# Performance work log

Hardware: AMD Instinct MI355X
Metric: run time of the kernel (lower is better)

Reference implementation:

```python
"""Hybrid bidirectional encoder trunk (2 interleaved layers) applied to two request groups with shared weights.

Layer i uses token mixer (i mod 2): mixer 0 is a bidirectional RWKV-7 time mixer, mixer 1 is grouped 2-D Fourier (FNet) mixing followed by a linear map.
Every layer is followed by a gated MLP with a centred depthwise convolution (width 3) over positions.
Pre-RMSNorm before each sub-layer, plain residual adds, one final RMSNorm. 16 learned meta tokens are prepended and dropped from the outputs.

Inputs:  x_prompt (BATCH, SEQ, D_MODEL), x_sample (DEC_BATCH, DEC_SEQ, D_MODEL), plus weights.
Outputs: (y_prompt (BATCH, SEQ, D_MODEL), y_sample (DEC_BATCH, DEC_SEQ, D_MODEL)).
"""
import jax, jax.numpy as jnp
from jax import lax

D_MODEL = 1024
BATCH = 32
SEQ = 2048
DEPTH = 2
DEC_BATCH = 16
DEC_SEQ = 4096

N_META = 16
N_MIXERS = 2
N_RWKV = (DEPTH + 1) // 2
N_FNET = DEPTH // 2
HEAD_SIZE = 64
N_HEADS = D_MODEL // HEAD_SIZE
DECAY_LORA = 64
AAA_LORA = 64
GATE_LORA = 160
N_MU = 6
FNET_GROUPS = 8
FNET_GROUP_DIM = D_MODEL // FNET_GROUPS
D_FF = 2816
CONV_WIDTH = 3
RMS_EPS = 1e-6
GN_EPS = 64e-5


def rmsnorm(x, g):
    xf = x.astype(jnp.float32)
    y = xf * lax.rsqrt(jnp.mean(xf * xf, axis=-1, keepdims=True) + RMS_EPS)
    return (y * g.astype(jnp.float32)).astype(x.dtype)


def split_heads(z):
    return z.reshape(z.shape[:-1] + (N_HEADS, HEAD_SIZE))


def _wkv_step(S, inp):
    r, decay, k, v, avec, b = inp
    sa = jnp.einsum('bhij,bhj->bhi', S, avec)
    S = S * decay[..., None, :] + sa[..., :, None] * b[..., None, :] + v[..., :, None] * k[..., None, :]
    out = jnp.einsum('bhij,bhj->bhi', S, r)
    return S, out


def wkv_scan(r, decay, k, v, avec, b, reverse):
    B, T, H, N = r.shape
    xs = tuple(jnp.moveaxis(z, 1, 0) for z in (r, decay, k, v, avec, b))
    S0 = jnp.zeros((B, H, N, N), jnp.float32)
    _, out = lax.scan(_wkv_step, S0, xs, reverse=reverse)
    return jnp.moveaxis(out, 0, 1)


def rwkv7_time_mix(h, mu, w_rkv, w0, w1, w2, a0, a1, a2, g1, g2, k_k, k_a, r_k, gn_w, gn_b, w_o):
    B, T, D = h.shape
    f32 = jnp.float32
    hp = jnp.pad(h, ((0, 0), (1, 1), (0, 0)))
    xx = 0.5 * (hp[:, :-2] + hp[:, 2:]) - h
    xr, xw, xk, xv, xa, xg = [h + xx * mu[i] for i in range(N_MU)]
    r = xr @ w_rkv[0]
    k = xk @ w_rkv[1]
    v = xv @ w_rkv[2]
    g = jax.nn.sigmoid(xg @ g1) @ g2
    w_lin = w0[:, None, None, :] + jnp.einsum('zbtr,zrd->zbtd', jnp.tanh(jnp.einsum('btd,zdr->zbtr', xw, w1)), w2)
    w_log = -jax.nn.softplus(-w_lin.astype(f32)) - 0.5
    decay = jnp.exp(-jnp.exp(w_log))
    a = jax.nn.sigmoid((a0[:, None, None, :] + jnp.einsum('zbtr,zrd->zbtd', jnp.einsum('btd,zdr->zbtr', xa, a1), a2)).astype(f32))
    rf = split_heads(r.astype(f32))
    vf = split_heads(v.astype(f32))
    kf = k.astype(f32)
    kk = split_heads(kf * k_k.astype(f32))
    kk = kk / jnp.maximum(jnp.sqrt(jnp.sum(kk * kk, axis=-1, keepdims=True)), 1e-12)
    k_dir = split_heads(kf[None] * (1.0 + (a - 1.0) * k_a.astype(f32)))
    b_dir = kk[None] * split_heads(a)
    decay_h = split_heads(decay)
    o_fwd = wkv_scan(rf, decay_h[0], k_dir[0], vf, -kk, b_dir[0], reverse=False)
    o_bwd = wkv_scan(rf, decay_h[1], k_dir[1], vf, -kk, b_dir[1], reverse=True)
    o = o_fwd + o_bwd
    mean = jnp.mean(o, axis=-1, keepdims=True)
    var = jnp.mean(jnp.square(o - mean), axis=-1, keepdims=True)
    o = ((o - mean) * lax.rsqrt(var + GN_EPS)).reshape(B, T, D) * gn_w.astype(f32) + gn_b.astype(f32)
    bonus = jnp.sum(jnp.sum(rf[None] * k_dir * r_k.astype(f32), axis=-1, keepdims=True), axis=0)
    o = o + (bonus * vf).reshape(B, T, D)
    return (o.astype(h.dtype) * g) @ w_o


def fourier_mix(h, w_f):
    B, T, D = h.shape
    hg = h.astype(jnp.float32).reshape(B, T, FNET_GROUPS, FNET_GROUP_DIM)
    f = jnp.fft.fftn(hg, axes=(1, 3), norm='ortho').real
    return f.reshape(B, T, D).astype(h.dtype) @ w_f


def conv_glu_ffn(h, w_in, conv_w, conv_b, w_out):
    u = h @ w_in
    act_in, lin = u[..., :D_FF], u[..., D_FF:]
    p = jnp.pad(act_in, ((0, 0), (1, 1), (0, 0)))
    c = p[:, :-2] * conv_w[0] + p[:, 1:-1] * conv_w[1] + p[:, 2:] * conv_w[2] + conv_b
    return (jax.nn.silu(c) * lin) @ w_out


def trunk(x, meta_tokens, norm_mix, norm_ffn, norm_final,
          rwkv_mu, rwkv_w_rkv, rwkv_w0, rwkv_w1, rwkv_w2, rwkv_a0, rwkv_a1, rwkv_a2,
          rwkv_g1, rwkv_g2, rwkv_k_k, rwkv_k_a, rwkv_r_k, rwkv_gn_w, rwkv_gn_b, rwkv_w_o,
          fnet_w_o, ffn_w_in, ffn_conv_w, ffn_conv_b, ffn_w_out):
    B = x.shape[0]
    meta = jnp.broadcast_to(meta_tokens.astype(x.dtype)[None], (B, N_META, D_MODEL))
    h = jnp.concatenate([meta, x], axis=1)
    for i in range(DEPTH):
        hn = rmsnorm(h, norm_mix[i])
        j = i // N_MIXERS
        if i % N_MIXERS == 0:
            h = h + rwkv7_time_mix(hn, rwkv_mu[j], rwkv_w_rkv[j], rwkv_w0[j], rwkv_w1[j], rwkv_w2[j],
                                   rwkv_a0[j], rwkv_a1[j], rwkv_a2[j], rwkv_g1[j], rwkv_g2[j],
                                   rwkv_k_k[j], rwkv_k_a[j], rwkv_r_k[j], rwkv_gn_w[j], rwkv_gn_b[j], rwkv_w_o[j])
        else:
            h = h + fourier_mix(hn, fnet_w_o[j])
        h = h + conv_glu_ffn(rmsnorm(h, norm_ffn[i]), ffn_w_in[i], ffn_conv_w[i], ffn_conv_b[i], ffn_w_out[i])
    return rmsnorm(h, norm_final)[:, N_META:]


def setup_inputs(seed: int = 0) -> dict:
    key = jax.random.key(seed)
    ks = jax.random.split(key, 32)
    nrm = jax.random.normal
    D = D_MODEL
    return {
        'x_prompt': nrm(ks[0], (BATCH, SEQ, D), jnp.float32),
        'x_sample': nrm(ks[1], (DEC_BATCH, DEC_SEQ, D), jnp.float32),
        'meta_tokens': nrm(ks[2], (N_META, D), jnp.float32),
        'norm_mix': 1.0 + 0.02 * nrm(ks[3], (DEPTH, D), jnp.float32),
        'norm_ffn': 1.0 + 0.02 * nrm(ks[4], (DEPTH, D), jnp.float32),
        'norm_final': 1.0 + 0.02 * nrm(ks[5], (D,), jnp.float32),
        'rwkv_mu': jax.random.uniform(ks[6], (N_RWKV, N_MU, D), jnp.float32),
        'rwkv_w_rkv': nrm(ks[7], (N_RWKV, 3, D, D), jnp.float32) * D ** -0.5,
        'rwkv_w0': jax.random.uniform(ks[8], (N_RWKV, 2, D), jnp.float32, -5.0, 1.0),
        'rwkv_w1': nrm(ks[9], (N_RWKV, 2, D, DECAY_LORA), jnp.float32) * D ** -0.5,
        'rwkv_w2': nrm(ks[10], (N_RWKV, 2, DECAY_LORA, D), jnp.float32) * 0.1 * DECAY_LORA ** -0.5,
        'rwkv_a0': 0.5 * nrm(ks[11], (N_RWKV, 2, D), jnp.float32),
        'rwkv_a1': nrm(ks[12], (N_RWKV, 2, D, AAA_LORA), jnp.float32) * D ** -0.5,
        'rwkv_a2': nrm(ks[13], (N_RWKV, 2, AAA_LORA, D), jnp.float32) * 0.1 * AAA_LORA ** -0.5,
        'rwkv_g1': nrm(ks[14], (N_RWKV, D, GATE_LORA), jnp.float32) * D ** -0.5,
        'rwkv_g2': nrm(ks[15], (N_RWKV, GATE_LORA, D), jnp.float32) * GATE_LORA ** -0.5,
        'rwkv_k_k': 0.85 + 0.02 * nrm(ks[16], (N_RWKV, D), jnp.float32),
        'rwkv_k_a': 1.0 + 0.02 * nrm(ks[17], (N_RWKV, D), jnp.float32),
        'rwkv_r_k': 0.1 * nrm(ks[18], (N_RWKV, N_HEADS, HEAD_SIZE), jnp.float32),
        'rwkv_gn_w': 1.0 + 0.02 * nrm(ks[19], (N_RWKV, D), jnp.float32),
        'rwkv_gn_b': 0.02 * nrm(ks[20], (N_RWKV, D), jnp.float32),
        'rwkv_w_o': nrm(ks[21], (N_RWKV, D, D), jnp.float32) * D ** -0.5,
        'fnet_w_o': nrm(ks[22], (N_FNET, D, D), jnp.float32) * D ** -0.5,
        'ffn_w_in': nrm(ks[23], (DEPTH, D, 2 * D_FF), jnp.float32) * D ** -0.5,
        'ffn_conv_w': nrm(ks[24], (DEPTH, CONV_WIDTH, D_FF), jnp.float32) * CONV_WIDTH ** -0.5,
        'ffn_conv_b': 0.02 * nrm(ks[25], (DEPTH, D_FF), jnp.float32),
        'ffn_w_out': nrm(ks[26], (DEPTH, D_FF, D), jnp.float32) * D_FF ** -0.5,
    }


def reference(x_prompt, x_sample, meta_tokens, norm_mix, norm_ffn, norm_final,
              rwkv_mu, rwkv_w_rkv, rwkv_w0, rwkv_w1, rwkv_w2, rwkv_a0, rwkv_a1, rwkv_a2,
              rwkv_g1, rwkv_g2, rwkv_k_k, rwkv_k_a, rwkv_r_k, rwkv_gn_w, rwkv_gn_b, rwkv_w_o,
              fnet_w_o, ffn_w_in, ffn_conv_w, ffn_conv_b, ffn_w_out):
    y_prompt = trunk(x_prompt, meta_tokens, norm_mix, norm_ffn, norm_final,
                     rwkv_mu, rwkv_w_rkv, rwkv_w0, rwkv_w1, rwkv_w2, rwkv_a0, rwkv_a1, rwkv_a2,
                     rwkv_g1, rwkv_g2, rwkv_k_k, rwkv_k_a, rwkv_r_k, rwkv_gn_w, rwkv_gn_b, rwkv_w_o,
                     fnet_w_o, ffn_w_in, ffn_conv_w, ffn_conv_b, ffn_w_out)
    y_sample = trunk(x_sample, meta_tokens, norm_mix, norm_ffn, norm_final,
                     rwkv_mu, rwkv_w_rkv, rwkv_w0, rwkv_w1, rwkv_w2, rwkv_a0, rwkv_a1, rwkv_a2,
                     rwkv_g1, rwkv_g2, rwkv_k_k, rwkv_k_a, rwkv_r_k, rwkv_gn_w, rwkv_gn_b, rwkv_w_o,
                     fnet_w_o, ffn_w_in, ffn_conv_w, ffn_conv_b, ffn_w_out)
    return (y_prompt, y_sample)
```

## Files before the change

kernel.hip:

```cpp
#include <hip/hip_runtime.h>
#include <hip/hip_cooperative_groups.h>
#include <cstdio>
namespace cg = cooperative_groups;

#ifndef MK_PER_PHASE
#define MK_PER_PHASE 0
#endif

#define LAS __attribute__((address_space(3)))
typedef unsigned short bf16_t;
typedef short bf16x8 __attribute__((ext_vector_type(8)));
typedef float f32x4 __attribute__((ext_vector_type(4)));
typedef unsigned u32x4 __attribute__((ext_vector_type(4)));
typedef unsigned u32x2 __attribute__((ext_vector_type(2)));
typedef float f32x2 __attribute__((ext_vector_type(2)));
typedef const __attribute__((address_space(4))) unsigned* cptr;

constexpr int D = 1024, DFF = 2816, NMETA = 16;
constexpr int RP = 33024;
constexpr int MT = RP / 256;
constexpr size_t SLOT = (size_t)RP * D * 2;
constexpr int NSLOT = 13;
constexpr size_t O_WRKV = NSLOT * SLOT;
constexpr size_t O_G1 = O_WRKV + (size_t)3072 * 1024 * 2;
constexpr size_t O_W1 = O_G1 + (size_t)256 * 1024 * 2;
constexpr size_t O_A1 = O_W1 + (size_t)256 * 1024 * 2;
constexpr size_t O_L2 = O_A1 + (size_t)256 * 1024 * 2;
constexpr size_t O_G2 = O_L2 + (size_t)4096 * 256 * 2;
constexpr size_t O_WO = O_G2 + (size_t)1024 * 256 * 2;
constexpr size_t O_WF = O_WO + (size_t)1024 * 1024 * 2;
constexpr size_t O_WIN = O_WF + (size_t)1024 * 1024 * 2;
constexpr size_t O_WOUT = O_WIN + (size_t)2 * 5632 * 1024 * 2;
constexpr size_t O_CHD = O_WOUT + (size_t)2 * 1024 * 2816 * 2;
constexpr int TP_P = 1088, TP_S = 2112, MP_P = 2304, MP_S = 4352;
constexpr size_t O_DFTP = O_CHD + (size_t)2048 * 1024 * 2;
constexpr size_t O_DFTS = O_DFTP + (size_t)MP_P * 2 * TP_P * 2;
constexpr size_t O_SS = O_DFTS + (size_t)MP_S * 2 * TP_S * 2;
constexpr size_t O_RSTD = O_SS + (size_t)3 * 16 * RP * 4;
constexpr size_t O_BONUS = O_RSTD + (size_t)3 * RP * 4;
constexpr size_t O_BAR = O_BONUS + (size_t)RP * 16 * 4;
constexpr size_t WS_END = O_BAR + 16384;

struct Params { const float* in[27]; float* out; unsigned char* ws; };
struct Ctx { int g, T, nseq, R, Tp, tm; const float* x; float* y; };

__device__ __forceinline__ Ctx get_ctx(const Params& p, int g) {
    Ctx c; c.g = g;
    if (g < 2) { c.T = 2064; c.nseq = 16; c.Tp = TP_P; c.tm = 9; c.x = p.in[0] + (size_t)g * 16 * 2048 * 1024; c.y = p.out + (size_t)g * 16 * 2048 * 1024; }
    else { c.T = 4112; c.nseq = 8; c.Tp = TP_S; c.tm = 17; c.x = p.in[1] + (size_t)(g - 2) * 8 * 4096 * 1024; c.y = p.out + (size_t)32 * 2048 * 1024 + (size_t)(g - 2) * 8 * 4096 * 1024; }
    c.R = c.nseq * c.T; return c;
}
__device__ __forceinline__ int ltid() { int t = threadIdx.x; asm volatile("" : "+v"(t)); return t; }
__device__ __forceinline__ unsigned char* slot(const Params& p, int i) { return p.ws + (size_t)i * SLOT; }

__device__ __forceinline__ unsigned pk2(float lo, float hi) { unsigned r; asm volatile("v_cvt_pk_bf16_f32 %0, %1, %2" : "=v"(r) : "v"(lo), "v"(hi)); return r; }
__device__ __forceinline__ float bflo(unsigned u) { return __uint_as_float(u << 16); }
__device__ __forceinline__ float bfhi(unsigned u) { return __uint_as_float(u & 0xffff0000u); }
__device__ __forceinline__ float wave_sum(float v) {
#pragma unroll
    for (int o = 1; o < 64; o <<= 1) v += __shfl_xor(v, o);
    return v;
}
__device__ __forceinline__ float sigmoidf_(float x) { return 1.f / (1.f + __expf(-x)); }
__device__ __forceinline__ void unpack16(const u32x4 a, const u32x4 b, float (&v)[16]) {
#pragma unroll
    for (int i = 0; i < 4; ++i) { v[2 * i] = bflo(a[i]); v[2 * i + 1] = bfhi(a[i]); v[8 + 2 * i] = bflo(b[i]); v[8 + 2 * i + 1] = bfhi(b[i]); }
}
__device__ __forceinline__ void load16bf(const unsigned char* base, size_t elem, float (&v)[16]) {
    const u32x4* q = (const u32x4*)(base + elem * 2); unpack16(q[0], q[1], v);
}
__device__ __forceinline__ void store16bf(unsigned char* base, size_t elem, const float (&v)[16]) {
    u32x4 a, b;
#pragma unroll
    for (int i = 0; i < 4; ++i) { a[i] = pk2(v[2 * i], v[2 * i + 1]); b[i] = pk2(v[8 + 2 * i], v[8 + 2 * i + 1]); }
    u32x4* q = (u32x4*)(base + elem * 2); q[0] = a; q[1] = b;
}
__device__ __forceinline__ void load16f(const float* src, float (&v)[16]) {
#pragma unroll
    for (int j = 0; j < 4; ++j) { f32x4 t = ((const f32x4*)src)[j]; v[4 * j] = t[0]; v[4 * j + 1] = t[1]; v[4 * j + 2] = t[2]; v[4 * j + 3] = t[3]; }
}

constexpr int BM = 256, BK = 64, HALF = 128, HTB = HALF * BK * 2, STAGE_BYTES = 8 * HTB;
// ... 4 lines not shown
enum { K_L1 = 0, K_L2, K_RES, K_U, K_CH, K_TD };
struct Unit { const char* A; const char* B; int pm, pn, job, s; };
struct GemmPh {
    int kind, nunits, lda, ldb, K, G, c;
    const char* A; const char* B;
    unsigned char* O; float* ss; const float* ssin; int ldo;
};

__device__ __forceinline__ bool next_unit(const GemmPh& P, const Params& p, const Ctx& cx, int i, Unit& u) {
    const long Lg = (long)i * P.G + P.c; if (Lg >= P.nunits) return false;
    const int L = (int)Lg; u.s = 0; u.job = 0;
    if (P.kind == K_L1) {
        const int pm = L / 15, jn = L % 15; int job, pn;
        if (jn < 12) { job = jn >> 2; pn = jn & 3; } else { job = 3 + (jn - 12); pn = 0; }
        const int aslot = job == 0 ? 1 : job == 1 ? 3 : job == 2 ? 4 : job == 3 ? 6 : job == 4 ? 2 : 5;
        u.A = (const char*)slot(p, aslot) + (size_t)pm * 256 * 2048;
        const size_t boff = job < 3 ? O_WRKV + ((size_t)job * 1024 + pn * 256) * 2048 : job == 3 ? O_G1 : job == 4 ? O_W1 : O_A1;
        u.B = (const char*)p.ws + boff; u.pm = pm; u.pn = pn; u.job = job;
    } else if (P.kind == K_L2) {
        const int pm = L / 20, jn = L % 20; const int job = jn < 16 ? 0 : 1, pn = jn < 16 ? jn : jn - 16;
        u.A = (const char*)slot(p, 10) + (job == 0 ? (size_t)RP * 512 : 0) + (size_t)pm * 256 * 512;
        u.B = (const char*)p.ws + (job == 0 ? O_L2 : O_G2) + (size_t)pn * 256 * 512; u.pm = pm; u.pn = pn; u.job = job;
    } else if (P.kind == K_RES) {
        const int pm = L >> 2, pn = L & 3;
        u.A = P.A + (size_t)pm * 256 * P.lda * 2; u.B = P.B + (size_t)pn * 256 * P.ldb * 2; u.pm = pm; u.pn = pn;
    } else if (P.kind == K_U) {
        const int pm = L / 22, pn = L % 22;
        u.A = P.A + (size_t)pm * 256 * 2048; u.B = P.B + (size_t)pn * 256 * 2048; u.pm = pm; u.pn = pn;
    } else if (P.kind == K_CH) {
        const int pn = L >> 3, pm = L & 7;
        u.A = P.A + (size_t)pm * 256 * 2048 + (pm & 3) * 512; u.B = (const char*)slot(p, pm < 4 ? 5 : 6) + (size_t)pn * 256 * 2048 + (pm & 3) * 512; u.pm = pm; u.pn = pn;
    } else {
        const int per = cx.tm * 4, s = L / per, rem = L % per, pm = rem >> 2, pn = rem & 3;
        u.A = P.A + (size_t)pm * 256 * P.lda * 2; u.B = P.B + ((size_t)s * 1024 + pn * 256) * P.ldb * 2; u.pm = pm; u.pn = pn; u.s = s;
    }
    return true;
}

__device__ __forceinline__ void st8(unsigned char* ptr, const f32x4 a, const f32x4 b) {
    u32x4 o; o[0] = pk2(a[0], a[1]); o[1] = pk2(a[2], a[3]); o[2] = pk2(b[0], b[1]); o[3] = pk2(b[2], b[3]); *(u32x4*)ptr = o;
}
__device__ __forceinline__ float decaymap(float w) {
    const float e = 0.6065306597f / (1.f + __expf(-w)); return __expf(-e) - 1.f;
}
__device__ __forceinline__ float act_apply(int act, float x) {
    if (act == 1) return 1.f / (1.f + __expf(-x));
    if (act == 2) return 1.f - 2.f / (__expf(2.f * x) + 1.f);
    if (act == 3) return decaymap(x);
    return x;
}

__device__ __forceinline__ float rstd16(const float* ss, int r) {
    float s = 0.f;
#pragma unroll
    for (int i = 0; i < 16; ++i) s += ss[(size_t)i * RP + r];
    return rsqrtf(s * (1.f / 1024.f) + 1e-6f);
}
__device__ __forceinline__ void epilogue(const GemmPh& P, const Params& p, const Ctx& cx, const f32x4 (&acc)[2][2][4][2], const Unit& u, int wr, int wc, int fr, int fq) {
    const int rbase = u.pm * 256 + wr * 64 + fr, cbase = u.pn * 256 + wc * 32 + 8 * fq;
    if (P.kind == K_L1 || P.kind == K_L2) {
        unsigned char* O; int ldo = 1024, coff = 0, act = 0, cvalid = 1 << 30; const float* bias = nullptr;
        if (P.kind == K_L1) {
            if (u.job < 3) { O = slot(p, 7 + u.job); }
            else if (u.job == 3) { O = slot(p, 10); ldo = 256; act = 1; }
            else if (u.job == 4) { O = slot(p, 10) + (size_t)RP * 512; ldo = 256; act = 2; cvalid = 128; }
            else { O = slot(p, 10) + (size_t)RP * 512; ldo = 256; coff = 128; cvalid = 128; }
        } else {
// ... 19 lines not shown
        unsigned char* H = P.O;
#pragma unroll
        for (int ai = 0; ai < 2; ++ai)
#pragma unroll
            for (int m = 0; m < 4; ++m) { if ((m & 1) == 0) __builtin_amdgcn_sched_barrier(0); const int r = rbase + ai * 128 + m * 16; float sq = 0.f;
#pragma unroll
                for (int bj = 0; bj < 2; ++bj) { unsigned char* ptr = H + ((size_t)r * 1024 + cbase + bj * 128) * 2;
                    const u32x4 old = *(const u32x4*)ptr; u32x4 o; const f32x4 a0 = acc[ai][bj][m][0], a1 = acc[ai][bj][m][1];
                    o[0] = pk2(bflo(old[0]) + a0[0], bfhi(old[0]) + a0[1]); o[1] = pk2(bflo(old[1]) + a0[2], bfhi(old[1]) + a0[3]);
                    o[2] = pk2(bflo(old[2]) + a1[0], bfhi(old[2]) + a1[1]); o[3] = pk2(bflo(old[3]) + a1[2], bfhi(old[3]) + a1[3]);
#pragma unroll
                    for (int i = 0; i < 4; ++i) { const float rl = bflo(o[i]), rh = bfhi(o[i]); sq += rl * rl + rh * rh; }
                    *(u32x4*)ptr = o; }
                if (P.ss) { sq += __shfl_xor(sq, 16); sq += __shfl_xor(sq, 32); if (fq == 0) P.ss[(size_t)(u.pn * 4 + wc) * RP + r] = sq; } }
    } else if (P.kind == K_U) {
#pragma unroll
        for (int ai = 0; ai < 2; ++ai)
#pragma unroll
            for (int m = 0; m < 4; ++m) { if ((m & 1) == 0) __builtin_amdgcn_sched_barrier(0); const int r = rbase + ai * 128 + m * 16; const float rs = P.ssin[r];
#pragma unroll
                for (int bj = 0; bj < 2; ++bj) st8(P.O + ((size_t)r * 5632 + cbase + bj * 128) * 2, acc[ai][bj][m][0] * rs, acc[ai][bj][m][1] * rs); }
    } else if (P.kind == K_CH) {
#pragma unroll
        for (int bj = 0; bj < 2; ++bj) { const int n0 = cbase + bj * 128; const int s = n0 / cx.Tp, t = n0 - s * cx.Tp;
#pragma unroll
            for (int ai = 0; ai < 2; ++ai)
#pragma unroll
                for (int m = 0; m < 4; ++m) { if ((m & 1) == 0) __builtin_amdgcn_sched_barrier(0); const int rr = rbase + ai * 128 + m * 16; const int cs = rr >> 10, ch = rr & 1023;
                    st8(P.O + ((((size_t)s * 1024 + ch) * 2 + cs) * cx.Tp + t) * 2, acc[ai][bj][m][0], acc[ai][bj][m][1]); } }
    } else {
#pragma unroll
        for (int ai = 0; ai < 2; ++ai)
#pragma unroll
            for (int m = 0; m < 4; ++m) { if ((m & 1) == 0) __builtin_amdgcn_sched_barrier(0); const int k = rbase + ai * 128 + m * 16; const size_t row = (size_t)u.s * cx.T + k;
#pragma unroll
                for (int bj = 0; bj < 2; ++bj) if (k < cx.T) st8(P.O + (row * 1024 + cbase + bj * 128) * 2, acc[ai][bj][m][0], acc[ai][bj][m][1]); }
    }
}

template <int KIND> __device__ __forceinline__ void gemm_phase(LAS unsigned char* lds, GemmPh P, const Params& p, const Ctx& cx) {
    P.kind = KIND;
    const int tid = ltid(), wid = __builtin_amdgcn_readfirstlane(tid >> 6), lane = tid & 63, wr = wid >> 2, wc = wid & 3, fr = lane & 15, fq = lane >> 4;
    const int nt = P.K / BK;
    unsigned voffA[2], voffB[2];
#pragma unroll
    for (int i = 0; i < 2; ++i) { int R, C; stage_rc(tid * 16 + i * 8192, R, C); const int Rb = (R & ~31) + perm32(R & 31);
        voffA[i] = (unsigned)(R * P.lda + C) * 2u; voffB[i] = (unsigned)(Rb * P.ldb + C) * 2u; }
    const size_t kstep = (size_t)(BK * 2);
    const size_t hstepA = (size_t)HALF * P.lda * 2, hstepB = (size_t)HALF * P.ldb * 2;
    const unsigned ldsw = (unsigned)wid * 1024u;
    const int aoff = lds_byte(wr * 64 + fr, fq * 8), boff = lds_byte(wc * 32 + fr, fq * 8);
#define PG8_SA(b, h) (((b) * 2 + (h)) * HTB)
#define PG8_SB(b, h) ((4 + (b) * 2 + (h)) * HTB)
#define PG8_STAGE(bufoff, gbase, voff) do { _Pragma("unroll") for (int _i = 0; _i < 2; ++_i) \
        __builtin_amdgcn_global_load_lds((const unsigned*)((const char*)(gbase) + (voff)[_i]), (LAS unsigned*)(lds + (bufoff) + ldsw + _i * 8192), 16, 0, 0); } while (0)
#define PG8_LDA(dst, b, h) do { _Pragma("unroll") for (int m = 0; m < 4; ++m) _Pragma("unroll") for (int k = 0; k < 2; ++k) dst[m][k] = *(const LAS bf16x8*)(lds + PG8_SA(b, h) + aoff + m * 2048 + k * 1024); } while (0)
#define PG8_LDB(dst, b, h) do { _Pragma("unroll") for (int n = 0; n < 2; ++n) _Pragma("unroll") for (int k = 0; k < 2; ++k) dst[n][k] = *(const LAS bf16x8*)(lds + PG8_SB(b, h) + boff + n * 2048 + k * 1024); } while (0)
#define PG8_MMA(ai, bj, At, Bt) do { __builtin_amdgcn_s_setprio(1); _Pragma("unroll") for (int m = 0; m < 4; ++m) _Pragma("unroll") for (int n = 0; n < 2; ++n) _Pragma("unroll") for (int k = 0; k < 2; ++k) \
        acc[ai][bj][m][n] = __builtin_amdgcn_mfma_f32_16x16x32_bf16(Bt[n][k], At[m][k], acc[ai][bj][m][n], 0, 0, 0); __builtin_amdgcn_s_setprio(0); } while (0)
#define PG8_WAIT_V(n) asm volatile("s_waitcnt vmcnt(" #n ")" ::: "memory")
#define PG8_WAIT_L(n) asm volatile("s_waitcnt lgkmcnt(" #n ")" ::: "memory")
#define PG8_BAR __builtin_amdgcn_s_barrier()
#define PG8_SCHED __builtin_amdgcn_sched_barrier(0)
    Unit cur, nxt; int ui = 0;
    if (!next_unit(P, p, cx, 0, cur)) return;
    f32x4 acc[2][2][4][2];
#pragma unroll
// ... 164 lines not shown
            ea_load_row(p, c, s, pos0 + i + 1, lane, nx);
            if (i < 15) ea_store_row(slot(p, 0), row0 + i + 1, lane, nx);
            ea_norm(nx, nw);
            float xx[16], o[16];
#pragma unroll
            for (int e = 0; e < 16; ++e) xx[e] = 0.5f * (prev[e] + nx[e]) - cur[e];
            for (int m = 0; m < 6; ++m) {
#pragma unroll
                for (int j = 0; j < 4; ++j) { const f32x4 t = *(const f32x4*)(p.in[6] + m * D + j * 256 + lane * 4);
#pragma unroll
                    for (int e = 0; e < 4; ++e) o[4 * j + e] = cur[4 * j + e] + xx[4 * j + e] * t[e]; }
                ea_store_row(slot(p, 1 + m), row0 + i, lane, o); }
#pragma unroll
            for (int e = 0; e < 16; ++e) { prev[e] = cur[e]; cur[e] = nx[e]; }
        }
    }
}

__device__ __forceinline__ void phase_prescan(const Params& p, const Ctx& c) {
    const int wave = __builtin_amdgcn_readfirstlane(ltid() >> 6), lane = ltid() & 63;
    const int gw = blockIdx.x * 8 + wave, NW = gridDim.x * 8; const int ch0 = lane * 16;
    float kkw[16], kaw[16], rkw[16];
    load16f(p.in[16] + ch0, kkw); load16f(p.in[17] + ch0, kaw); load16f(p.in[18] + ch0, rkw);
    float* bonus = (float*)(p.ws + O_BONUS);
    for (int row = gw; row < c.R; row += NW) {
        const size_t e = (size_t)row * 1024 + ch0;
        float k[16], a0[16], a1[16], r[16];
        load16bf(slot(p, 8), e, k); load16bf(slot(p, 3), e, a0); load16bf(slot(p, 4), e, a1); load16bf(slot(p, 7), e, r);
        float kk[16], n2 = 0.f;
#pragma unroll
        for (int i = 0; i < 16; ++i) { kk[i] = k[i] * kkw[i]; n2 += kk[i] * kk[i]; }
        n2 += __shfl_xor(n2, 1); n2 += __shfl_xor(n2, 2);
        const float inv = 1.f / fmaxf(sqrtf(n2), 1e-12f);
        float kd0[16], kd1[16], bon = 0.f;
#pragma unroll
        for (int i = 0; i < 16; ++i) { kk[i] *= inv; kd0[i] = k[i] * (1.f + (a0[i] - 1.f) * kaw[i]); kd1[i] = k[i] * (1.f + (a1[i] - 1.f) * kaw[i]);
            bon += r[i] * (kd0[i] + kd1[i]) * rkw[i]; a0[i] *= kk[i]; a1[i] *= kk[i]; }
        bon += __shfl_xor(bon, 1); bon += __shfl_xor(bon, 2);
        if ((lane & 3) == 0) bonus[(size_t)row * 16 + (lane >> 2)] = bon;
        store16bf(slot(p, 8), e, kk); store16bf(slot(p, 3), e, a0); store16bf(slot(p, 4), e, a1);
        store16bf(slot(p, 6), e, kd0); store16bf(slot(p, 10), e, kd1);
    }
}

__device__ __forceinline__ float half_sum(float x) {
    const unsigned a = __float_as_uint(x); auto r = __builtin_amdgcn_permlane32_swap(a, a, false, false);
    return __uint_as_float(r[0]) + __uint_as_float(r[1]);
}
__device__ __forceinline__ float ldbf(const unsigned char* base, int idx) { return __uint_as_float(((unsigned)((const bf16_t*)base)[idx]) << 16); }
__device__ __forceinline__ float quarter_sum(float x) {
    const unsigned a = __float_as_uint(x); auto r = __builtin_amdgcn_permlane16_swap(a, a, false, false);
    return half_sum(__uint_as_float(r[0]) + __uint_as_float(r[1]));
}
template <int RPL, int JP, int RING>
__device__ __forceinline__ void scan_items(LAS unsigned char* lds, const Params& p, const Ctx& c) {
    constexpr int LR = 64 / JP, NJ = 64 / JP, ROWS = LR * RPL, WPS = 64 / ROWS, NQ = NJ / 4, BQ = RPL == 2 ? 1 : 2, NB = NQ / BQ;
    const int tid = ltid(); const int wave = __builtin_amdgcn_readfirstlane(tid >> 6), lane = tid & 63;
    const int nitem = c.nseq * 32 * WPS; const int lr = lane % LR, jp = lane / LR;
    LAS float* wb = (LAS float*)(lds + wave * 16384);
    LAS float* oring = wb + 1024;
    for (int w = blockIdx.x + gridDim.x * wave; w < nitem; w += gridDim.x * 8) {
        const int q = w / WPS, rq = w % WPS; const int dir = q & 1, hh = (q >> 1) & 15, s = q >> 5;
        const size_t e0 = (size_t)s * c.T * 1024 + hh * 64;
        const unsigned char* Rb = slot(p, 7) + e0 * 2; const unsigned char* Kkb = slot(p, 8) + e0 * 2; const unsigned char* Vb = slot(p, 9) + e0 * 2;
        const unsigned char* Ngb = slot(p, 1 + dir) + e0 * 2; const unsigned char* Bdb = slot(p, 3 + dir) + e0 * 2;
        const unsigned char* Kdb = slot(p, dir ? 10 : 6) + e0 * 2; unsigned char* Ob = slot(p, 11 + dir) + e0 * 2;
        const int vrow0 = rq * ROWS + lr;
        const int step = dir ? -2048 : 2048; const long ro0 = dir ? (long)(c.T - 1) * 2048 : 0;
        f32x2 S2[RPL][NJ / 2];
#pragma unroll
        for (int a_ = 0; a_ < RPL; ++a_)
#pragma unroll
            for (int j = 0; j < NJ / 2; ++j) S2[a_][j] = (f32x2){0.f, 0.f};
        float xr[RING][5 + RPL];
#define SCAN_LD(dst, tt) do { const int _t = (tt) < c.T ? (tt) : c.T - 1; const long _r = ro0 + (long)_t * step; \
            dst[0] = ldbf(Kkb + _r, lane); dst[1] = ldbf(Ngb + _r, lane); dst[2] = ldbf(Bdb + _r, lane); dst[3] = ldbf(Kdb + _r, lane); dst[4] = ldbf(Rb + _r, lane); \
            _Pragma("unroll") for (int _a = 0; _a < RPL; ++_a) dst[5 + _a] = ldbf(Vb + _r, vrow0 + _a * LR); } while (0)
#define SCAN_RD4(dst, base, jj) do { _Pragma("unroll") for (int _h = 0; _h < BQ; ++_h) { dst[4 * _h] = ((const LAS f32x4*)((base) + 64))[(jj) + _h]; dst[4 * _h + 1] = ((const LAS f32x4*)((base) + 128))[(jj) + _h]; \
            dst[4 * _h + 2] = ((const LAS f32x4*)((base) + 192))[(jj) + _h]; dst[4 * _h + 3] = ((const LAS f32x4*)((base) + 256))[(jj) + _h]; } } while (0)
        float vi[RPL];
        { float x[5 + RPL]; SCAN_LD(x, 0); wb[lane] = x[0]; wb[64 + lane] = x[1]; wb[128 + lane] = x[2]; wb[192 + lane] = x[3]; wb[256 + lane] = x[4];
#pragma unroll
          for (int a_ = 0; a_ < RPL; ++a_) vi[a_] = x[5 + a_]; }
#pragma unroll
        for (int k = 1; k < RING; ++k) SCAN_LD(xr[k], k);
        SCAN_LD(xr[0], RING);
        f32x4 kq[NQ];
#pragma unroll
        for (int j = 0; j < NQ; ++j) kq[j] = ((const LAS f32x4*)(wb + jp * NJ))[j];
        int fstart = 0;
        for (int tb = 0; tb < c.T; tb += RING) {
#pragma unroll
            for (int k = 0; k < RING; ++k) {
                const int t = tb + k;
                const LAS float* sb = wb + (k & 1) * 512 + jp * NJ; LAS float* sn = wb + ((k + 1) & 1) * 512;
                f32x4 PQ[2][4 * BQ];
                SCAN_RD4(PQ[0], sb, 0);
                __builtin_amdgcn_sched_barrier(0);
                float sa[RPL];
#pragma unroll
                for (int a_ = 0; a_ < RPL; ++a_) { f32x2 a0 = (f32x2){0.f, 0.f}, a1 = (f32x2){0.f, 0.f};
#pragma unroll
                    for (int j = 0; j < NQ; ++j) { a0 = __builtin_elementwise_fma(S2[a_][2 * j], (f32x2){kq[j][0], kq[j][1]}, a0); a1 = __builtin_elementwise_fma(S2[a_][2 * j + 1], (f32x2){kq[j][2], kq[j][3]}, a1); }
                    sa[a_] = (a0[0] + a0[1]) + (a1[0] + a1[1]); }
                float (&xs)[5 + RPL] = xr[(k + 1) % RING];
                sn[lane] = xs[0]; sn[64 + lane] = xs[1]; sn[128 + lane] = xs[2]; sn[192 + lane] = xs[3]; sn[256 + lane] = xs[4];
                float vcur[RPL];
#pragma unroll
                for (int a_ = 0; a_ < RPL; ++a_) { vcur[a_] = vi[a_]; vi[a_] = xs[5 + a_]; }
                SCAN_LD(xs, t + 1 + RING);
                f32x2 sa2[RPL], v2[RPL], oa0[RPL], oa1[RPL];
#pragma unroll
                for (int a_ = 0; a_ < RPL; ++a_) { const float sr = -(JP == 2 ? half_sum(sa[a_]) : quarter_sum(sa[a_])); sa2[a_] = (f32x2){sr, sr}; v2[a_] = (f32x2){vcur[a_], vcur[a_]};
                    oa0[a_] = (f32x2){0.f, 0.f}; oa1[a_] = (f32x2){0.f, 0.f}; }
#pragma unroll
                for (int b_ = 0; b_ < NB; ++b_) {
                    if (b_ + 1 < NB) { SCAN_RD4(PQ[(b_ + 1) & 1], sb, BQ * (b_ + 1)); }
                    else {
#pragma unroll
                        for (int j = 0; j < NQ; ++j) kq[j] = ((const LAS f32x4*)(sn + jp * NJ))[j];
                    }
                    __builtin_amdgcn_sched_barrier(0);
#pragma unroll
                    for (int h_ = 0; h_ < BQ; ++h_) { const f32x4 g4 = PQ[b_ & 1][4 * h_], b4 = PQ[b_ & 1][4 * h_ + 1], d4 = PQ[b_ & 1][4 * h_ + 2], r4 = PQ[b_ & 1][4 * h_ + 3]; const int j_ = 2 * (BQ * b_ + h_);
#pragma unroll
                        for (int a_ = 0; a_ < RPL; ++a_) { f32x2 s0 = S2[a_][j_], s1 = S2[a_][j_ + 1];
                            s0 = __builtin_elementwise_fma(s0, (f32x2){g4[0], g4[1]}, s0); s1 = __builtin_elementwise_fma(s1, (f32x2){g4[2], g4[3]}, s1);
                            s0 = __builtin_elementwise_fma(sa2[a_], (f32x2){b4[0], b4[1]}, s0); s1 = __builtin_elementwise_fma(sa2[a_], (f32x2){b4[2], b4[3]}, s1);
                            s0 = __builtin_elementwise_fma(v2[a_], (f32x2){d4[0], d4[1]}, s0); s1 = __builtin_elementwise_fma(v2[a_], (f32x2){d4[2], d4[3]}, s1);
                            S2[a_][j_] = s0; S2[a_][j_ + 1] = s1;
                            oa0[a_] = __builtin_elementwise_fma(s0, (f32x2){r4[0], r4[1]}, oa0[a_]); oa1[a_] = __builtin_elementwise_fma(s1, (f32x2){r4[2], r4[3]}, oa1[a_]); } }
                    __builtin_amdgcn_sched_barrier(0);
                }
#pragma unroll
                for (int a_ = 0; a_ < RPL; ++a_) { const float os_ = (oa0[a_][0] + oa0[a_][1]) + (oa1[a_][0] + oa1[a_][1]); const float ov = JP == 2 ? half_sum(os_) : quarter_sum(os_);
                    if (jp == 0) oring[(t & 63) * ROWS + a_ * LR + lr] = ov; }
            }
            const int tend = tb + RING, nfl = tend - fstart;
            if (nfl == 64 || tend >= c.T) {
// ... 8 lines not shown
}
__device__ __forceinline__ void phase_scan(LAS unsigned char* lds, const Params& p, const Ctx& c) {
    if (c.g < 2) scan_items<1, 2, 8>(lds, p, c); else scan_items<1, 4, 8>(lds, p, c);
}

__device__ __forceinline__ void phase_postscan(const Params& p, const Ctx& c) {
    const int wave = __builtin_amdgcn_readfirstlane(ltid() >> 6), lane = ltid() & 63;
    const int gw = blockIdx.x * 8 + wave, NW = gridDim.x * 8; const int ch0 = lane * 16;
    float gw_[16], gb_[16]; load16f(p.in[19] + ch0, gw_); load16f(p.in[20] + ch0, gb_);
    const float* bonus = (const float*)(p.ws + O_BONUS);
    for (int row = gw; row < c.R; row += NW) {
        const size_t e = (size_t)row * 1024 + ch0;
        float of[16], ob[16], v[16], g[16];
        load16bf(slot(p, 11), e, of); load16bf(slot(p, 12), e, ob); load16bf(slot(p, 9), e, v); load16bf(slot(p, 5), e, g);
        float sum = 0.f;
#pragma unroll
        for (int i = 0; i < 16; ++i) { of[i] += ob[i]; sum += of[i]; }
        sum += __shfl_xor(sum, 1); sum += __shfl_xor(sum, 2); const float mean = sum * (1.f / 64.f);
        float var = 0.f;
#pragma unroll
        for (int i = 0; i < 16; ++i) { of[i] -= mean; var += of[i] * of[i]; }
        var += __shfl_xor(var, 1); var += __shfl_xor(var, 2); const float rs = rsqrtf(var * (1.f / 64.f) + 64e-5f);
        const float bon = bonus[(size_t)row * 16 + (lane >> 2)];
#pragma unroll
        for (int i = 0; i < 16; ++i) of[i] = (of[i] * rs * gw_[i] + gb_[i] + bon * v[i]) * g[i];
        store16bf(slot(p, 1), e, of);
    }
}

__device__ __forceinline__ void phase_glu(const Params& p, const Ctx& c, int layer) {
    const size_t gt = (size_t)blockIdx.x * 512 + ltid(), NT = (size_t)gridDim.x * 512;
    const unsigned char* U = slot(p, 1); unsigned char* Aout = slot(p, 7);
    const float* cw = p.in[24] + (size_t)layer * 3 * DFF; const float* cb = p.in[25] + (size_t)layer * DFF;
    const size_t nitem = (size_t)c.R * 352;
    for (size_t it = gt; it < nitem; it += NT) {
        const int row = (int)(it / 352), cc = (int)(it % 352) * 8; const int pos = row % c.T;
        const unsigned char* ur = U + (size_t)row * 5632 * 2 + cc * 2;
        const u32x4 z = (u32x4){0u, 0u, 0u, 0u};
        const u32x4 pm = pos > 0 ? *(const u32x4*)(ur - 5632 * 2) : z, pc = *(const u32x4*)ur, pp = pos < c.T - 1 ? *(const u32x4*)(ur + 5632 * 2) : z;
        const u32x4 ln = *(const u32x4*)(ur + DFF * 2);
        float w0[8], w1[8], w2[8], bb[8];
#pragma unroll
        for (int h = 0; h < 2; ++h) { const f32x4 a = *(const f32x4*)(cw + cc + 4 * h), b = *(const f32x4*)(cw + DFF + cc + 4 * h), d = *(const f32x4*)(cw + 2 * DFF + cc + 4 * h), e = *(const f32x4*)(cb + cc + 4 * h);
#pragma unroll
            for (int i = 0; i < 4; ++i) { w0[4 * h + i] = a[i]; w1[4 * h + i] = b[i]; w2[4 * h + i] = d[i]; bb[4 * h + i] = e[i]; } }
        u32x4 o;
#pragma unroll
        for (int i = 0; i < 4; ++i) {
            const float c0 = bflo(pm[i]) * w0[2 * i] + bflo(pc[i]) * w1[2 * i] + bflo(pp[i]) * w2[2 * i] + bb[2 * i];
            const float c1 = bfhi(pm[i]) * w0[2 * i + 1] + bfhi(pc[i]) * w1[2 * i + 1] + bfhi(pp[i]) * w2[2 * i + 1] + bb[2 * i + 1];
            o[i] = pk2(c0 * sigmoidf_(c0) * bflo(ln[i]), c1 * sigmoidf_(c1) * bfhi(ln[i])); }
        *(u32x4*)(Aout + ((size_t)row * DFF + cc) * 2) = o;
    }
}

__device__ __forceinline__ void phase_final(const Params& p, const Ctx& c) {
    const int wave = __builtin_amdgcn_readfirstlane(ltid() >> 6), lane = ltid() & 63;
    const int gw = blockIdx.x * 8 + wave, NW = gridDim.x * 8; const int ch0 = lane * 16;
    float nf[16]; load16f(p.in[5] + ch0, nf);
    const int To = c.T - NMETA, nrow = c.nseq * To;
    for (int q = gw; q < nrow; q += NW) {
        const int s = q / To, po = q - s * To; const size_t row = (size_t)s * c.T + NMETA + po;
        float h[16]; load16bf(slot(p, 0), row * 1024 + ch0, h);
        float ss = 0.f;
#pragma unroll
        for (int i = 0; i < 16; ++i) ss += h[i] * h[i];
        ss = wave_sum(ss); const float rs = rsqrtf(ss * (1.f / 1024.f) + 1e-6f);
        float* dst = c.y + (size_t)q * 1024 + ch0;
#pragma unroll
        for (int j = 0; j < 4; ++j) { f32x4 o; o[0] = h[4 * j] * rs * nf[4 * j]; o[1] = h[4 * j + 1] * rs * nf[4 * j + 1]; o[2] = h[4 * j + 2] * rs * nf[4 * j + 2]; o[3] = h[4 * j + 3] * rs * nf[4 * j + 3]; ((f32x4*)dst)[j] = o; }
    }
}


#define XB_TMO      128
#define XB_XCNT(j)  (256  + 64 * (j))
#define XB_XSUB(j)  (1280 + 64 * (j))
#define XB_XGEN(j)  (2304 + 64 * (j))
#define XB_TOP      3328
#define XB_TOPGEN   3392
#define XCD_BAR_WORDS 3456
#define XB_SPIN_CAP (1u << 18)
__device__ __forceinline__ unsigned xb_ld(unsigned* p)              { return __hip_atomic_load(p, __ATOMIC_RELAXED, __HIP_MEMORY_SCOPE_AGENT); }
__device__ __forceinline__ unsigned xb_add(unsigned* p, unsigned v) { return __hip_atomic_fetch_add(p, v, __ATOMIC_RELAXED, __HIP_MEMORY_SCOPE_AGENT); }
__device__ __forceinline__ unsigned xb_xcc_id() { return (unsigned)__builtin_amdgcn_s_getreg((3 << 11) | 20) & 0xFu; }
// ... 76 lines not shown
            }
        }
        store16bf(slot(p, 5), (size_t)q * 1024 + ch0, oc); store16bf(slot(p, 6), (size_t)q * 1024 + ch0, os);
    }
}

__device__ __forceinline__ void run_phase(LAS unsigned char* lds, const Params& p, int ph) {
    if (ph == 0) { prep_phase(lds, p); return; }
    const int g = (ph - 1) / NSUB, sp = (ph - 1) % NSUB; const Ctx c = get_ctx(p, g);
    GemmPh P; P.G = gridDim.x; P.c = blockIdx.x; P.A = nullptr; P.B = nullptr; P.O = nullptr; P.ss = nullptr; P.ssin = nullptr; P.ldo = 0; P.kind = -1;
    float* ssb = (float*)(p.ws + O_SS); const float* rsb = (const float*)(p.ws + O_RSTD);
    switch (sp) {
    case 1: P.kind = K_L1; P.nunits = MT * 15; P.lda = 1024; P.ldb = 1024; P.K = 1024; break;
    case 2: P.kind = K_L2; P.nunits = MT * 20; P.lda = 256; P.ldb = 256; P.K = 256; break;
    case 6: P.kind = K_RES; P.nunits = MT * 4; P.lda = 1024; P.ldb = 1024; P.K = 1024; P.A = (const char*)slot(p, 1); P.B = (const char*)p.ws + O_WO; P.O = slot(p, 0); P.ss = ssb; break;
    case 8: case 16: { const int l = sp == 8 ? 0 : 1; P.kind = K_U; P.nunits = MT * 22; P.lda = 1024; P.ldb = 1024; P.K = 1024; P.A = (const char*)slot(p, 0); P.B = (const char*)p.ws + O_WIN + (size_t)l * 5632 * 1024 * 2;
        P.O = slot(p, 1); P.ssin = rsb + (l ? 2 * RP : 0); } break;
    case 10: case 18: { const int l = sp == 10 ? 0 : 1; P.kind = K_RES; P.nunits = MT * 4; P.lda = DFF; P.ldb = DFF; P.K = DFF; P.A = (const char*)slot(p, 7); P.B = (const char*)p.ws + O_WOUT + (size_t)l * 1024 * DFF * 2;
        P.O = slot(p, 0); P.ss = l ? nullptr : ssb + 16 * RP; } break;
    case 12: P.kind = K_CH; P.nunits = (c.nseq * c.Tp / 256) * 8; P.lda = 1024; P.ldb = 1024; P.K = 256; P.A = (const char*)p.ws + O_CHD; P.B = (const char*)slot(p, 5); P.O = slot(p, 1); break;
    case 13: P.kind = K_TD; P.nunits = c.nseq * c.tm * 4; P.lda = 2 * c.Tp; P.ldb = 2 * c.Tp; P.K = 2 * c.Tp; P.A = (const char*)p.ws + (g < 2 ? O_DFTP : O_DFTS); P.B = (const char*)slot(p, 1); P.O = slot(p, 4); break;
    case 14: P.kind = K_RES; P.nunits = MT * 4; P.lda = 1024; P.ldb = 1024; P.K = 1024; P.A = (const char*)slot(p, 4); P.B = (const char*)p.ws + O_WF; P.O = slot(p, 0); P.ss = ssb + 2 * 16 * RP; break;
    default: break;
    }
    if (P.kind >= 0) {
        switch (P.kind) {
        case K_L1: gemm_phase<K_L1>(lds, P, p, c); break;
        case K_L2: gemm_phase<K_L2>(lds, P, p, c); break;
        case K_RES: gemm_phase<K_RES>(lds, P, p, c); break;
        case K_U: gemm_phase<K_U>(lds, P, p, c); break;
        case K_CH: gemm_phase<K_CH>(lds, P, p, c); break;
        default: gemm_phase<K_TD>(lds, P, p, c); break;
        }
        return;
    }
    if (sp == 0) phase_mix(p, c);
    else if (sp == 3) phase_prescan(p, c);
    else if (sp == 4) phase_scan(lds, p, c);
    else if (sp == 5) phase_postscan(p, c);
    else if (sp == 11) phase_fold(p, c);
    else if (sp == 7 || sp == 15) phase_rstd(p, sp == 7 ? 0 : 2);
    else if (sp == 9 || sp == 17) phase_glu(p, c, sp == 9 ? 0 : 1);
    else phase_final(p, c);
}

__global__ void __launch_bounds__(512, 2) mega(Params p, int ph_lo, int ph_hi) {
    extern __shared__ __attribute__((aligned(16))) unsigned char shm[];
    LAS unsigned char* lds = (LAS unsigned char*)shm;
    cg::grid_group grid = cg::this_grid();
    volatile LAS unsigned* st = (volatile LAS unsigned*)(lds + STAGE_BYTES);
    if (threadIdx.x == 0) { st[0] = 0u; st[1] = 0u; }
    __syncthreads();
    const XcdBarrier xb = xcd_barrier_post((unsigned*)(p.ws + O_BAR), st);
    for (int ph = ph_lo; ph < ph_hi; ++ph) {
        if (ph == ph_lo + 1) grid.sync();
        else if (ph > ph_lo) xcd_barrier(xb);
        run_phase(lds, p, ph);
    }
}

extern "C" void kernel_launch(void* const* d_in, const int* in_sizes, int n_in, void* d_out, int out_size, void* d_ws, size_t ws_size, hipStream_t stream) {
    static int grid = 0;
    if (grid == 0) {
        if (n_in != 27 || ws_size < WS_END) { fprintf(stderr, "kernel_launch: need 27 inputs and %zu B of workspace (got %d, %zu)\n", (size_t)WS_END, n_in, ws_size); grid = -1; return; }
        int dev = 0, cus = 0, per_cu = 0;
        hipGetDevice(&dev); hipDeviceGetAttribute(&cus, hipDeviceAttributeMultiprocessorCount, dev);
// ... 21 lines not shown
```

Measured before the change: 18.88 ms.

## Skip meta-token rows in DFT GEMM, fuse decay scaling into scan, strip-tile conv

The K_TD time-DFT GEMM now covers one fewer 256-row tile per sequence. It starts at row NMETA, skipping rows 0-14 (whose outputs are dropped later), and row 15 is computed by a separate per-wave dot-product pass after the GEMM. The prescan no longer writes the a*kk and k-deformation tensors to several slots; the scan recomputes them on the fly from kk and the a vector with k_a. This trades extra per-step ALU work for fewer workspace writes and reads. The GLU/conv phase now walks 16-row strips, reusing neighbour rows from registers and loading conv weights once per strip, though the workspace slot remapping risks aliasing errors.

```diff
diff --git a/kernel.hip b/kernel.hip
--- a/kernel.hip
+++ b/kernel.hip
@@ -46,8 +46,8 @@
 
 __device__ __forceinline__ Ctx get_ctx(const Params& p, int g) {
     Ctx c; c.g = g;
-    if (g < 2) { c.T = 2064; c.nseq = 16; c.Tp = TP_P; c.tm = 9; c.x = p.in[0] + (size_t)g * 16 * 2048 * 1024; c.y = p.out + (size_t)g * 16 * 2048 * 1024; }
-    else { c.T = 4112; c.nseq = 8; c.Tp = TP_S; c.tm = 17; c.x = p.in[1] + (size_t)(g - 2) * 8 * 4096 * 1024; c.y = p.out + (size_t)32 * 2048 * 1024 + (size_t)(g - 2) * 8 * 4096 * 1024; }
+    if (g < 2) { c.T = 2064; c.nseq = 16; c.Tp = TP_P; c.tm = 8; c.x = p.in[0] + (size_t)g * 16 * 2048 * 1024; c.y = p.out + (size_t)g * 16 * 2048 * 1024; }
+    else { c.T = 4112; c.nseq = 8; c.Tp = TP_S; c.tm = 16; c.x = p.in[1] + (size_t)(g - 2) * 8 * 4096 * 1024; c.y = p.out + (size_t)32 * 2048 * 1024 + (size_t)(g - 2) * 8 * 4096 * 1024; }
     c.R = c.nseq * c.T; return c;
 }
 __device__ __forceinline__ int ltid() { int t = threadIdx.x; asm volatile("" : "+v"(t)); return t; }
@@ -118,7 +118,7 @@
         u.A = P.A + (size_t)pm * 256 * 2048 + (pm & 3) * 512; u.B = (const char*)slot(p, pm < 4 ? 5 : 6) + (size_t)pn * 256 * 2048 + (pm & 3) * 512; u.pm = pm; u.pn = pn;
     } else {
         const int per = cx.tm * 4, s = L / per, rem = L % per, pm = rem >> 2, pn = rem & 3;
-        u.A = P.A + (size_t)pm * 256 * P.lda * 2; u.B = P.B + ((size_t)s * 1024 + pn * 256) * P.ldb * 2; u.pm = pm; u.pn = pn; u.s = s;
+        u.A = P.A + (size_t)(NMETA + pm * 256) * P.lda * 2; u.B = P.B + ((size_t)s * 1024 + pn * 256) * P.ldb * 2; u.pm = pm; u.pn = pn; u.s = s;
     }
     return true;
 }
@@ -204,7 +204,7 @@
 #pragma unroll
         for (int ai = 0; ai < 2; ++ai)
 #pragma unroll
-            for (int m = 0; m < 4; ++m) { if ((m & 1) == 0) __builtin_amdgcn_sched_barrier(0); const int k = rbase + ai * 128 + m * 16; const size_t row = (size_t)u.s * cx.T + k;
+            for (int m = 0; m < 4; ++m) { if ((m & 1) == 0) __builtin_amdgcn_sched_barrier(0); const int k = NMETA + rbase + ai * 128 + m * 16; const size_t row = (size_t)u.s * cx.T + k;
 #pragma unroll
                 for (int bj = 0; bj < 2; ++bj) if (k < cx.T) st8(P.O + (row * 1024 + cbase + bj * 128) * 2, acc[ai][bj][m][0], acc[ai][bj][m][1]); }
     }
@@ -435,14 +435,13 @@
         for (int i = 0; i < 16; ++i) { kk[i] = k[i] * kkw[i]; n2 += kk[i] * kk[i]; }
         n2 += __shfl_xor(n2, 1); n2 += __shfl_xor(n2, 2);
         const float inv = 1.f / fmaxf(sqrtf(n2), 1e-12f);
-        float kd0[16], kd1[16], bon = 0.f;
-#pragma unroll
-        for (int i = 0; i < 16; ++i) { kk[i] *= inv; kd0[i] = k[i] * (1.f + (a0[i] - 1.f) * kaw[i]); kd1[i] = k[i] * (1.f + (a1[i] - 1.f) * kaw[i]);
-            bon += r[i] * (kd0[i] + kd1[i]) * rkw[i]; a0[i] *= kk[i]; a1[i] *= kk[i]; }
+        float bon = 0.f;
+#pragma unroll
+        for (int i = 0; i < 16; ++i) { kk[i] *= inv; const float kd0 = k[i] * (1.f + (a0[i] - 1.f) * kaw[i]), kd1 = k[i] * (1.f + (a1[i] - 1.f) * kaw[i]);
+            bon += r[i] * (kd0 + kd1) * rkw[i]; }
         bon += __shfl_xor(bon, 1); bon += __shfl_xor(bon, 2);
         if ((lane & 3) == 0) bonus[(size_t)row * 16 + (lane >> 2)] = bon;
-        store16bf(slot(p, 8), e, kk); store16bf(slot(p, 3), e, a0); store16bf(slot(p, 4), e, a1);
-        store16bf(slot(p, 6), e, kd0); store16bf(slot(p, 10), e, kd1);
+        store16bf(slot(p, 6), e, kk);
     }
 }
 
@@ -465,9 +464,10 @@
     for (int w = blockIdx.x + gridDim.x * wave; w < nitem; w += gridDim.x * 8) {
         const int q = w / WPS, rq = w % WPS; const int dir = q & 1, hh = (q >> 1) & 15, s = q >> 5;
         const size_t e0 = (size_t)s * c.T * 1024 + hh * 64;
-        const unsigned char* Rb = slot(p, 7) + e0 * 2; const unsigned char* Kkb = slot(p, 8) + e0 * 2; const unsigned char* Vb = slot(p, 9) + e0 * 2;
+        const unsigned char* Rb = slot(p, 7) + e0 * 2; const unsigned char* Kkb = slot(p, 6) + e0 * 2; const unsigned char* Vb = slot(p, 9) + e0 * 2;
         const unsigned char* Ngb = slot(p, 1 + dir) + e0 * 2; const unsigned char* Bdb = slot(p, 3 + dir) + e0 * 2;
-        const unsigned char* Kdb = slot(p, dir ? 10 : 6) + e0 * 2; unsigned char* Ob = slot(p, 11 + dir) + e0 * 2;
+        const unsigned char* Kdb = slot(p, 8) + e0 * 2; unsigned char* Ob = slot(p, 11 + dir) + e0 * 2;
+        const float kaj = p.in[17][hh * 64 + lane];
         const int vrow0 = rq * ROWS + lr;
         const int step = dir ? -2048 : 2048; const long ro0 = dir ? (long)(c.T - 1) * 2048 : 0;
         f32x2 S2[RPL][NJ / 2];
@@ -482,7 +482,7 @@
 #define SCAN_RD4(dst, base, jj) do { _Pragma("unroll") for (int _h = 0; _h < BQ; ++_h) { dst[4 * _h] = ((const LAS f32x4*)((base) + 64))[(jj) + _h]; dst[4 * _h + 1] = ((const LAS f32x4*)((base) + 128))[(jj) + _h]; \
             dst[4 * _h + 2] = ((const LAS f32x4*)((base) + 192))[(jj) + _h]; dst[4 * _h + 3] = ((const LAS f32x4*)((base) + 256))[(jj) + _h]; } } while (0)
         float vi[RPL];
-        { float x[5 + RPL]; SCAN_LD(x, 0); wb[lane] = x[0]; wb[64 + lane] = x[1]; wb[128 + lane] = x[2]; wb[192 + lane] = x[3]; wb[256 + lane] = x[4];
+        { float x[5 + RPL]; SCAN_LD(x, 0); wb[lane] = x[0]; wb[64 + lane] = x[1]; wb[128 + lane] = x[0] * x[2]; wb[192 + lane] = x[3] * (1.f + (x[2] - 1.f) * kaj); wb[256 + lane] = x[4];
 #pragma unroll
           for (int a_ = 0; a_ < RPL; ++a_) vi[a_] = x[5 + a_]; }
 #pragma unroll
@@ -507,7 +507,7 @@
                     for (int j = 0; j < NQ; ++j) { a0 = __builtin_elementwise_fma(S2[a_][2 * j], (f32x2){kq[j][0], kq[j][1]}, a0); a1 = __builtin_elementwise_fma(S2[a_][2 * j + 1], (f32x2){kq[j][2], kq[j][3]}, a1); }
                     sa[a_] = (a0[0] + a0[1]) + (a1[0] + a1[1]); }
                 float (&xs)[5 + RPL] = xr[(k + 1) % RING];
-                sn[lane] = xs[0]; sn[64 + lane] = xs[1]; sn[128 + lane] = xs[2]; sn[192 + lane] = xs[3]; sn[256 + lane] = xs[4];
+                sn[lane] = xs[0]; sn[64 + lane] = xs[1]; sn[128 + lane] = xs[0] * xs[2]; sn[192 + lane] = xs[3] * (1.f + (xs[2] - 1.f) * kaj); sn[256 + lane] = xs[4];
                 float vcur[RPL];
 #pragma unroll
                 for (int a_ = 0; a_ < RPL; ++a_) { vcur[a_] = vi[a_]; vi[a_] = xs[5 + a_]; }
@@ -582,25 +582,30 @@
     const size_t gt = (size_t)blockIdx.x * 512 + ltid(), NT = (size_t)gridDim.x * 512;
     const unsigned char* U = slot(p, 1); unsigned char* Aout = slot(p, 7);
     const float* cw = p.in[24] + (size_t)layer * 3 * DFF; const float* cb = p.in[25] + (size_t)layer * DFF;
-    const size_t nitem = (size_t)c.R * 352;
+    const size_t nitem = (size_t)(c.R / 16) * 352;
     for (size_t it = gt; it < nitem; it += NT) {
-        const int row = (int)(it / 352), cc = (int)(it % 352) * 8; const int pos = row % c.T;
-        const unsigned char* ur = U + (size_t)row * 5632 * 2 + cc * 2;
+        const int strip = (int)(it / 352), cc = (int)(it % 352) * 8; const int row0 = strip * 16, pos0 = row0 % c.T;
+        float w0[8], w1[8], w2[8], bb[8];
+#pragma unroll
+        for (int h = 0; h < 2; ++h) { const f32x4 a = *(const f32x4*)(cw + cc + 4 * h), b = *(const f32x4*)(cw + DFF + cc + 4 * h), d = *(const f32x4*)(cw + 2 * DFF + cc + 4 * h), e = *(const f32x4*)(cb + cc + 4 * h);
+#pragma unroll
+            for (int i = 0; i < 4; ++i) { w0[4 * h + i] = a[i]; w1[4 * h + i] = b[i]; w2[4 * h + i] = d[i]; bb[4 * h + i] = e[i]; } }
+        const unsigned char* ur = U + (size_t)row0 * 5632 * 2 + cc * 2;
         const u32x4 z = (u32x4){0u, 0u, 0u, 0u};
-        const u32x4 pm = pos > 0 ? *(const u32x4*)(ur - 5632 * 2) : z, pc = *(const u32x4*)ur, pp = pos < c.T - 1 ? *(const u32x4*)(ur + 5632 * 2) : z;
-        const u32x4 ln = *(const u32x4*)(ur + DFF * 2);
-        float w0[8], w1[8], w2[8], bb[8];
-#pragma unroll
-        for (int h = 0; h < 2; ++h) { const f32x4 a = *(const f32x4*)(cw + cc + 4 * h), b = *(const f32x4*)(cw + DFF + cc + 4 * h), d = *(const f32x4*)(cw + 2 * DFF + cc + 4 * h), e = *(const f32x4*)(cb + cc + 4 * h);
-#pragma unroll
-            for (int i = 0; i < 4; ++i) { w0[4 * h + i] = a[i]; w1[4 * h + i] = b[i]; w2[4 * h + i] = d[i]; bb[4 * h + i] = e[i]; } }
-        u32x4 o;
-#pragma unroll
-        for (int i = 0; i < 4; ++i) {
-            const float c0 = bflo(pm[i]) * w0[2 * i] + bflo(pc[i]) * w1[2 * i] + bflo(pp[i]) * w2[2 * i] + bb[2 * i];
-            const float c1 = bfhi(pm[i]) * w0[2 * i + 1] + bfhi(pc[i]) * w1[2 * i + 1] + bfhi(pp[i]) * w2[2 * i + 1] + bb[2 * i + 1];
-            o[i] = pk2(c0 * sigmoidf_(c0) * bflo(ln[i]), c1 * sigmoidf_(c1) * bfhi(ln[i])); }
-        *(u32x4*)(Aout + ((size_t)row * DFF + cc) * 2) = o;
+        u32x4 pm = pos0 > 0 ? *(const u32x4*)(ur - 5632 * 2) : z, pc = *(const u32x4*)ur;
+#pragma unroll 4
+        for (int i = 0; i < 16; ++i) {
+            const u32x4 pp = (pos0 + i < c.T - 1) ? *(const u32x4*)(ur + 5632 * 2) : z;
+            const u32x4 ln = *(const u32x4*)(ur + DFF * 2);
+            u32x4 o;
+#pragma unroll
+            for (int e = 0; e < 4; ++e) {
+                const float c0 = bflo(pm[e]) * w0[2 * e] + bflo(pc[e]) * w1[2 * e] + bflo(pp[e]) * w2[2 * e] + bb[2 * e];
+                const float c1 = bfhi(pm[e]) * w0[2 * e + 1] + bfhi(pc[e]) * w1[2 * e + 1] + bfhi(pp[e]) * w2[2 * e + 1] + bb[2 * e + 1];
+                o[e] = pk2(c0 * sigmoidf_(c0) * bflo(ln[e]), c1 * sigmoidf_(c1) * bfhi(ln[e])); }
+            *(u32x4*)(Aout + ((size_t)(row0 + i) * DFF + cc) * 2) = o;
+            pm = pc; pc = pp; ur += 5632 * 2;
+        }
     }
 }
 
@@ -743,6 +748,16 @@
         case K_CH: gemm_phase<K_CH>(lds, P, p, c); break;
         default: gemm_phase<K_TD>(lds, P, p, c); break;
         }
+        if (sp == 13) {
+            const int tid = ltid(); const int wave = __builtin_amdgcn_readfirstlane(tid >> 6), lane = tid & 63; const int K2 = 2 * c.Tp;
+            const bf16_t* drow = (const bf16_t*)P.A + (size_t)(NMETA - 1) * K2; const bf16_t* yT = (const bf16_t*)slot(p, 1); bf16_t* F = (bf16_t*)slot(p, 4);
+            for (int it = blockIdx.x * 8 + wave; it < c.nseq * 1024; it += gridDim.x * 8) {
+                const int s = it >> 10, ch = it & 1023; const bf16_t* yr = yT + ((size_t)s * 1024 + ch) * K2; float acc = 0.f;
+                for (int kk = lane * 2; kk < K2; kk += 128) { const unsigned a = *(const unsigned*)(drow + kk), b = *(const unsigned*)(yr + kk); acc += bflo(a) * bflo(b) + bfhi(a) * bfhi(b); }
+                acc = wave_sum(acc);
+                if (lane == 0) F[((size_t)s * c.T + (NMETA - 1)) * 1024 + ch] = (bf16_t)(pk2(acc, 0.f) & 0xffffu);
+            }
+        }
         return;
     }
     if (sp == 0) phase_mix(p, c);
```

Result: no change. 18.56 ms (-1.7%).
